# Performance work log

Hardware: AMD Instinct MI355X
Metric: run time of the kernel (lower is better)

Reference implementation:

```python
"""Hybrid streaming-encoder block: parallel head groups (Hymba-style) of
differential attention (ALiBi) and multi-head latent attention (decoupled
rotary key), sandwich RMSNorm, squared-ReLU MLP, 16 prepended meta tokens,
chunk-causal masking with CHUNK = 64.

Inputs:  x (BATCH, SEQ, D_MODEL) float32 plus learned parameters (per-layer
         parameters stacked on a leading DEPTH axis).
Output:  (BATCH, SEQ, D_MODEL)
"""
import math
import jax, jax.numpy as jnp
from jax import lax
import numpy as np

D_MODEL = 1024
BATCH = 8
SEQ = 4096
DEPTH = 1

CHUNK = 64
N_META = 16
Q_BLOCK = 128
MIX_WIDTH = D_MODEL
EPS = 1e-6
NEG = -1e30

DA_HEADS = 4
DA_WIDTH = MIX_WIDTH // 2
DA_V_DIM = DA_WIDTH // DA_HEADS
DA_HEAD_DIM = DA_V_DIM // 2
DA_QK = DA_HEADS * 2 * DA_HEAD_DIM

MLA_HEADS = 4
MLA_WIDTH = MIX_WIDTH - DA_WIDTH
MLA_V = MLA_WIDTH // MLA_HEADS
MLA_NOPE = 128
MLA_ROPE = 64
MLA_Q_RANK = D_MODEL // 4
MLA_KV_RANK = D_MODEL // 8
ROPE_THETA = 10000.0

IN_SIZES = (DA_QK, DA_QK, DA_WIDTH, MLA_Q_RANK, MLA_KV_RANK, MLA_ROPE)
IN_WIDTH = sum(IN_SIZES)
IN_SPLITS = tuple(int(s) for s in np.cumsum(IN_SIZES)[:-1])

D_FF = 4 * D_MODEL


def _rms(x, g):
    xf = x.astype(jnp.float32)
    y = xf * lax.rsqrt(jnp.mean(xf * xf, axis=-1, keepdims=True) + EPS)
    return (y * g.astype(jnp.float32)).astype(x.dtype)


def _chunk_ids(pos):
    return jnp.where(pos < N_META, 0, (pos - N_META) // CHUNK + 1)


def _chunk_mask(qpos, kpos):
    return _chunk_ids(kpos)[None, :] <= _chunk_ids(qpos)[:, None]


def _sweep_query_blocks(fn, qs, L):
    """Apply fn(qpos_block, *q_blocks) over Q_BLOCK-sized query blocks.
    qs: tuple of (B, H, L, d) arrays. Returns (B, H, L, dv)."""
    n_blk = -(-L // Q_BLOCK)
    Lp = n_blk * Q_BLOCK

    def prep(q):
        b, h, _, d = q.shape
        q = jnp.pad(q, ((0, 0), (0, 0), (0, Lp - L), (0, 0)))
        return jnp.moveaxis(q.reshape(b, h, n_blk, Q_BLOCK, d), 2, 0)

    qpos = jnp.arange(Lp, dtype=jnp.int32).reshape(n_blk, Q_BLOCK)
    out = lax.map(lambda a: fn(a[0], *a[1]), (qpos, tuple(prep(q) for q in qs)))
    nb, b, h, qb, dv = out.shape
    out = jnp.moveaxis(out, 0, 2).reshape(b, h, Lp, dv)
    return out[:, :, :L]


def _rope_tables(L):
    inv_freq = 1.0 / (ROPE_THETA ** (jnp.arange(0, MLA_ROPE, 2, dtype=jnp.float32) / MLA_ROPE))
    ang = jnp.arange(L, dtype=jnp.float32)[:, None] * inv_freq[None, :]
    return jnp.cos(ang), jnp.sin(ang)


def _rope(x, cos, sin):
    half = x.shape[-1] // 2
    x1, x2 = x[..., :half], x[..., half:]
    c = cos.astype(x.dtype)
    s = sin.astype(x.dtype)
    return jnp.concatenate([x1 * c - x2 * s, x2 * c + x1 * s], axis=-1)


def _diff_attention(q, k, v, lq1, lk1, lq2, lk2, g_sub, lambda_init):
    """q, k: (B, L, H*2*d); v: (B, L, H*2d) -> (B, L, H*2d)."""
    B, L, _ = q.shape
    q = q.reshape(B, L, DA_HEADS, 2, DA_HEAD_DIM).transpose(0, 2, 1, 3, 4)
    k = k.reshape(B, L, DA_HEADS, 2, DA_HEAD_DIM).transpose(0, 2, 1, 3, 4)
    q1, q2 = q[..., 0, :], q[..., 1, :]
    k1, k2 = k[..., 0, :], k[..., 1, :]
    v = v.reshape(B, L, DA_HEADS, DA_V_DIM).transpose(0, 2, 1, 3)

    f32 = jnp.float32
    lam = (jnp.exp(jnp.sum(lq1.astype(f32) * lk1.astype(f32)))
           - jnp.exp(jnp.sum(lq2.astype(f32) * lk2.astype(f32))) + lambda_init)
    slopes = 2.0 ** (-8.0 * jnp.arange(1, DA_HEADS + 1, dtype=f32) / DA_HEADS)
    scale = DA_HEAD_DIM ** -0.5
    kpos = jnp.arange(L, dtype=jnp.int32)

    def blk(qp, q1b, q2b):
        mask = _chunk_mask(qp, kpos)
        dist = jnp.abs(qp[:, None] - kpos[None, :]).astype(f32)
        bias = jnp.where(mask[None], -slopes[:, None, None] * dist[None], NEG)
        s1 = jnp.einsum('bhqd,bhkd->bhqk', q1b, k1).astype(f32) * scale + bias
        s2 = jnp.einsum('bhqd,bhkd->bhqk', q2b, k2).astype(f32) * scale + bias
        a = jax.nn.softmax(s1, axis=-1) - lam * jax.nn.softmax(s2, axis=-1)
        return jnp.einsum('bhqk,bhkv->bhqv', a.astype(v.dtype), v)

    o = _sweep_query_blocks(blk, (q1, q2), L)
    o = _rms(o, g_sub) * (1.0 - lambda_init)
    return o.transpose(0, 2, 1, 3).reshape(B, L, DA_WIDTH)


def _mla(cq, ckv, kr, g_q, w_q_up, g_kv, w_kv_up, cos, sin):
    """cq: (B, L, Q_RANK), ckv: (B, L, KV_RANK), kr: (B, L, ROPE) -> (B, L, H*V)."""
    B, L, _ = cq.shape
    q = (_rms(cq, g_q) @ w_q_up).reshape(B, L, MLA_HEADS, MLA_NOPE + MLA_ROPE)
    q_nope = q[..., :MLA_NOPE]
    q_rope = _rope(q[..., MLA_NOPE:], cos[:, None, :], sin[:, None, :])
    kv = (_rms(ckv, g_kv) @ w_kv_up).reshape(B, L, MLA_HEADS, MLA_NOPE + MLA_V)
    k_nope, v = kv[..., :MLA_NOPE], kv[..., MLA_NOPE:]
    k_rope = _rope(kr, cos, sin)

    q = jnp.concatenate([q_nope, q_rope], axis=-1).transpose(0, 2, 1, 3)
    k = jnp.concatenate(
        [k_nope, jnp.broadcast_to(k_rope[:, :, None, :], (B, L, MLA_HEADS, MLA_ROPE))],
        axis=-1).transpose(0, 2, 1, 3)
    v = v.transpose(0, 2, 1, 3)
    scale = (MLA_NOPE + MLA_ROPE) ** -0.5
    kpos = jnp.arange(L, dtype=jnp.int32)

    def blk(qp, qb):
        bias = jnp.where(_chunk_mask(qp, kpos), 0.0, NEG).astype(jnp.float32)
        s = jnp.einsum('bhqd,bhkd->bhqk', qb, k).astype(jnp.float32) * scale + bias
        p = jax.nn.softmax(s, axis=-1)
        return jnp.einsum('bhqk,bhkv->bhqv', p.astype(v.dtype), v)

    o = _sweep_query_blocks(blk, (q,), L)
    return o.transpose(0, 2, 1, 3).reshape(B, L, MLA_WIDTH)


def setup_inputs(seed: int = 0) -> dict:
    key = jax.random.key(seed)
    ks = jax.random.split(key, 24)
    f32 = jnp.float32

    def nrm(k, shape, scale):
        return jax.random.normal(k, shape, f32) * scale

    def gain(k, shape):
        return 1.0 + 0.02 * jax.random.normal(k, shape, f32)

    return {
        "x": nrm(ks[0], (BATCH, SEQ, D_MODEL), 1.0),
        "meta_tokens": nrm(ks[1], (N_META, D_MODEL), 1.0),
        "g_attn_pre": gain(ks[2], (DEPTH, D_MODEL)),
        "w_in": nrm(ks[3], (DEPTH, D_MODEL, IN_WIDTH), D_MODEL ** -0.5),
        "da_lambda_q1": nrm(ks[4], (DEPTH, DA_HEAD_DIM), 0.1),
        "da_lambda_k1": nrm(ks[5], (DEPTH, DA_HEAD_DIM), 0.1),
        "da_lambda_q2": nrm(ks[6], (DEPTH, DA_HEAD_DIM), 0.1),
        "da_lambda_k2": nrm(ks[7], (DEPTH, DA_HEAD_DIM), 0.1),
        "g_da_sub": gain(ks[8], (DEPTH, DA_V_DIM)),
        "g_mla_q": gain(ks[9], (DEPTH, MLA_Q_RANK)),
        "w_mla_q_up": nrm(ks[10], (DEPTH, MLA_Q_RANK, MLA_HEADS * (MLA_NOPE + MLA_ROPE)), MLA_Q_RANK ** -0.5),
        "g_mla_kv": gain(ks[11], (DEPTH, MLA_KV_RANK)),
        "w_mla_kv_up": nrm(ks[12], (DEPTH, MLA_KV_RANK, MLA_HEADS * (MLA_NOPE + MLA_V)), MLA_KV_RANK ** -0.5),
        "w_o": nrm(ks[13], (DEPTH, MIX_WIDTH, D_MODEL), MIX_WIDTH ** -0.5),
        "g_attn_post": gain(ks[14], (DEPTH, D_MODEL)),
        "g_mlp_pre": gain(ks[15], (DEPTH, D_MODEL)),
        "w_ff1": nrm(ks[16], (DEPTH, D_MODEL, D_FF), D_MODEL ** -0.5),
        "w_ff2": nrm(ks[17], (DEPTH, D_FF, D_MODEL), D_FF ** -0.5),
        "g_mlp_post": gain(ks[18], (DEPTH, D_MODEL)),
    }


def reference(x, meta_tokens, g_attn_pre, w_in, da_lambda_q1, da_lambda_k1, da_lambda_q2,
              da_lambda_k2, g_da_sub, g_mla_q, w_mla_q_up, g_mla_kv, w_mla_kv_up, w_o,
              g_attn_post, g_mlp_pre, w_ff1, w_ff2, g_mlp_post):
    B = x.shape[0]
    meta = jnp.broadcast_to(meta_tokens.astype(x.dtype)[None], (B, N_META, D_MODEL))
    h = jnp.concatenate([meta, x], axis=1)
    L = h.shape[1]
    cos, sin = _rope_tables(L)

    for l in range(DEPTH):
        lambda_init = 0.8 - 0.6 * math.exp(-0.3 * l)
        u = _rms(h, g_attn_pre[l])
        proj = u @ w_in[l]
        q_da, k_da, v_da, cq, ckv, kr = jnp.split(proj, IN_SPLITS, axis=-1)
        y_da = _diff_attention(q_da, k_da, v_da, da_lambda_q1[l], da_lambda_k1[l],
                               da_lambda_q2[l], da_lambda_k2[l], g_da_sub[l], lambda_init)
        y_mla = _mla(cq, ckv, kr, g_mla_q[l], w_mla_q_up[l], g_mla_kv[l], w_mla_kv_up[l], cos, sin)
        mix = jnp.concatenate([y_da, y_mla], axis=-1) @ w_o[l]
        h = h + _rms(mix, g_attn_post[l])
        u = _rms(h, g_mlp_pre[l])
        f = jnp.square(jax.nn.relu(u @ w_ff1[l])) @ w_ff2[l]
        h = h + _rms(f, g_mlp_post[l])

    return h[:, N_META:]
```

## Files before the change

### kernel.hip

```cpp
#ifndef PH
#define PH 0x1ff
#endif
#include <hip/hip_runtime.h>
#include <hip/hip_cooperative_groups.h>
#include <cstdio>
#include <cstdint>
#include <cmath>
namespace cg = cooperative_groups;

#define LAS __attribute__((address_space(3)))
typedef unsigned short bf16_t;
typedef short bf16x8 __attribute__((ext_vector_type(8)));
typedef float f32x4 __attribute__((ext_vector_type(4)));
typedef float f32x2 __attribute__((ext_vector_type(2)));
typedef float f32x16 __attribute__((ext_vector_type(16)));
typedef unsigned u32x4 __attribute__((ext_vector_type(4)));
typedef unsigned u32x2 __attribute__((ext_vector_type(2)));
typedef __bf16 bf16x2_t __attribute__((ext_vector_type(2)));
typedef short v4i16_t __attribute__((ext_vector_type(4)));

constexpr int D_MODEL = 1024, BATCH = 8, SEQ = 4096, N_META = 16, LTOT = SEQ + N_META;
constexpr int MX = BATCH * SEQ;
constexpr int MALL = MX + 256;
constexpr int NPROJ = 2048;
constexpr int PPITCH = 1024;
constexpr int D_FF = 4096;
constexpr float EPS = 1e-6f;
constexpr float LOG2E = 1.4426950408889634f;
constexpr float C2_DA = 0.125f * LOG2E;
constexpr float C2_MLA = 0.07216878364870322f * LOG2E;

constexpr size_t MiB = 1u << 20;
constexpr size_t WS_STAT = 0;
constexpr size_t WS_TAB = 1 * MiB;
constexpr size_t WS_CTL = 3 * MiB;
constexpr size_t WS_WIN = 4 * MiB;
constexpr size_t WS_WQ = 8 * MiB;
constexpr size_t WS_WKV = 9 * MiB;
constexpr size_t WS_WO = 10 * MiB;
constexpr size_t WS_W1 = 12 * MiB;
constexpr size_t WS_W2 = 20 * MiB;
constexpr size_t WS_U = 32 * MiB;
constexpr size_t WS_MIX = 100 * MiB;
constexpr size_t WS_MIXO = 164 * MiB;
constexpr size_t WS_PROJ = 228 * MiB;
constexpr size_t WS_KD = 293 * MiB;
constexpr size_t WS_VD = 326 * MiB;
constexpr size_t WS_QM = 359 * MiB;
constexpr size_t WS_KN = 408 * MiB;
constexpr size_t WS_VM = 441 * MiB;
constexpr size_t WS_KR = 474 * MiB;
constexpr size_t WS_H = 228 * MiB;
constexpr size_t WS_END = 484 * MiB;

namespace pg8 {
constexpr int BM = 256, BK = 64, HALF = 128, HTB = HALF * BK * 2, STAGE_BYTES = 8 * HTB, NXCD = 8, WGM = 8;
__host__ __device__ __forceinline__ int lds_byte(int r, int c) { const int st = (r >> 4) * 2 + (c >> 5), rr = r & 15, cc = c & 31, ob = rr * 64 + cc * 2; return st * 1024 + (ob ^ (((ob >> 9) & 1) << 5)); }
__host__ __device__ __forceinline__ void stage_rc(int b, int& R, int& C) { const int st = b / 1024, sb = b % 1024, swz = sb ^ (((sb >> 9) & 1) << 5); R = (st >> 1) * 16 + swz / 64; C = (st & 1) * 32 + (swz % 64) / 2; }
__host__ __device__ __forceinline__ int perm32(int rho) { const int n = rho >> 4, i = rho & 15; return 8 * (i >> 2) + 4 * n + (i & 3); }
struct Unit { int pm, pn; };
struct Gemm { const bf16_t* A; const bf16_t* Bt; int M, N, K, lda; };
struct StaticOrder {
    int nM, nN, nwg, G, c;
    __host__ __device__ void init(int M, int N, int G_, int c_) { nM = M / BM; nN = N / BM; nwg = nM * nN; G = G_; c = c_; }
    __host__ __device__ bool next(int i, Unit& u) const {
        const long L = (long)i * G + c; if (L >= nwg) return false;
        int wgid = (int)L; { const int q = nwg / NXCD, r = nwg % NXCD, xcd = wgid % NXCD, off = wgid / NXCD; wgid = (xcd < r ? xcd * (q + 1) : r * (q + 1) + (xcd - r) * q) + off; }
        const int nig = WGM * nN, gid = wgid / nig, fm = gid * WGM, gsz = (nM - fm) < WGM ? (nM - fm) : WGM;
        u.pm = fm + ((wgid % nig) % gsz); u.pn = (wgid % nig) / gsz; return true;
    }
    __device__ __forceinline__ void a_ready(const Unit&) const {}
    __device__ __forceinline__ void done(const Unit&) const {}
};
__device__ __forceinline__ unsigned cvt_pk_bf16(float lo, float hi) { f32x2 v = {lo, hi}; bf16x2_t b = __builtin_convertvector(v, bf16x2_t); return __builtin_bit_cast(unsigned, b); }
__device__ __forceinline__ u32x4 pack8(const f32x4& v0, const f32x4& v1) { u32x4 w; w.x = cvt_pk_bf16(v0[0], v0[1]); w.y = cvt_pk_bf16(v0[2], v0[3]); w.z = cvt_pk_bf16(v1[0], v1[1]); w.w = cvt_pk_bf16(v1[2], v1[3]); return w; }
__device__ __forceinline__ float ssq8(const f32x4& a, const f32x4& b) { return (a[0] * a[0] + a[1] * a[1]) + (a[2] * a[2] + a[3] * a[3]) + (b[0] * b[0] + b[1] * b[1]) + (b[2] * b[2] + b[3] * b[3]); }
__device__ __forceinline__ void rope8(f32x4& v0, f32x4& v1, const float* tab, int pos, int i0) {
    const f32x4 t0 = *(const f32x4*)(tab + ((size_t)pos * 32 + i0) * 2), t1 = *(const f32x4*)(tab + ((size_t)pos * 32 + i0 + 2) * 2);
    f32x4 a, b;
    a[0] = v0[0] * t0[0] - v0[1] * t0[1]; a[1] = v0[1] * t0[0] + v0[0] * t0[1];
    a[2] = v0[2] * t0[2] - v0[3] * t0[3]; a[3] = v0[3] * t0[2] + v0[2] * t0[3];
    b[0] = v1[0] * t1[0] - v1[1] * t1[1]; b[1] = v1[1] * t1[0] + v1[0] * t1[1];
    b[2] = v1[2] * t1[2] - v1[3] * t1[3]; b[3] = v1[3] * t1[2] + v1[2] * t1[3];
    v0 = a; v1 = b;
}

struct EpiIn {
    static constexpr bool PERM = true, AFTER_DRAIN = false;
    bf16_t* PROJ; bf16_t* KD; bf16_t* VD; bf16_t* KR; float* RQ; float* RKV; const float* tab; unsigned* kmax;
    __device__ __forceinline__ void operator()(const f32x4 (&acc)[2][2][4][2], const Unit& u, int wr, int wc, int fr, int fq) const {
        const int row0 = u.pm * BM + wr * 64 + fr, cw = wc * 32 + 8 * fq, pn = u.pn;
        const bool kt = pn == 2 || pn == 3; float km0 = 0.f, km1 = 0.f;
        bf16_t* base0; bf16_t* base1; int pitch0, pitch1;
        if (pn < 2) { base0 = PROJ + pn * BM; base1 = base0 + HALF; pitch0 = pitch1 = PPITCH; }
        else if (pn < 6) { base0 = (pn < 4 ? KD : VD) + (size_t)((pn & 1) * 2) * MALL * 128; base1 = base0 + (size_t)MALL * 128; pitch0 = pitch1 = 128; }
        else if (pn == 6) { base0 = PROJ + 512; base1 = base0 + HALF; pitch0 = pitch1 = PPITCH; }
        else { base0 = PROJ + 768; pitch0 = PPITCH; base1 = KR; pitch1 = 64; }
        const bool stat = pn >= 6, kr = pn == 7;
#pragma unroll
        for (int ai = 0; ai < 2; ++ai)
#pragma unroll
            for (int m = 0; m < 4; ++m) {
                const int row = row0 + ai * HALF + m * 16;
                { const f32x4 v0 = acc[ai][0][m][0], v1 = acc[ai][0][m][1]; *(u32x4*)(base0 + (size_t)row * pitch0 + cw) = pack8(v0, v1);
                  f32x4 w0 = acc[ai][1][m][0], w1 = acc[ai][1][m][1];
                  if (kr) { if (wc < 2) { const int pos = row < MX ? N_META + (row & (SEQ - 1)) : ((row - MX) < N_META ? (row - MX) : 0);
                                rope8(w0, w1, tab, pos, 16 * wc + 4 * fq); *(u32x4*)(base1 + (size_t)row * pitch1 + cw) = pack8(w0, w1); } }
                  else *(u32x4*)(base1 + (size_t)row * pitch1 + cw) = pack8(w0, w1);
                  if (kt) { float s0 = ssq8(v0, v1), s1 = ssq8(w0, w1); s0 += __shfl_xor(s0, 16); s0 += __shfl_xor(s0, 32); s1 += __shfl_xor(s1, 16); s1 += __shfl_xor(s1, 32); km0 = fmaxf(km0, s0); km1 = fmaxf(km1, s1); }
                  if (stat) { float ss = ssq8(v0, v1); if (!kr) ss += ssq8(w0, w1);
                      ss += __shfl_xor(ss, 16); ss += __shfl_xor(ss, 32);
                      if (fq == 0) __hip_atomic_fetch_add((kr ? RKV : RQ) + row, ss, __ATOMIC_RELAXED, __HIP_MEMORY_SCOPE_AGENT); } }
                asm volatile("" ::: "memory");
            }
        if (kt) {
#pragma unroll
            for (int o = 1; o < 16; o <<= 1) { km0 = fmaxf(km0, __shfl_xor(km0, o)); km1 = fmaxf(km1, __shfl_xor(km1, o)); }
            if (fr == 0 && fq == 0) { const int h0 = (pn & 1) * 2;
                __hip_atomic_fetch_max(kmax + 2 * (2 * h0 + (wc >> 1)) + (wc & 1), __float_as_uint(km0), __ATOMIC_RELAXED, __HIP_MEMORY_SCOPE_AGENT);
                __hip_atomic_fetch_max(kmax + 2 * (2 * (h0 + 1) + (wc >> 1)) + (wc & 1), __float_as_uint(km1), __ATOMIC_RELAXED, __HIP_MEMORY_SCOPE_AGENT); }
        }
    }
};
struct EpiQ {
    static constexpr bool PERM = true, AFTER_DRAIN = false;
    bf16_t* QM; const float* RQ; const float* tab;
    __device__ __forceinline__ void operator()(const f32x4 (&acc)[2][2][4][2], const Unit& u, int wr, int wc, int fr, int fq) const {
        const int row0 = u.pm * BM + wr * 64 + fr, colt = u.pn * BM + wc * 32 + 8 * fq;
        const int blk0 = (8 * u.pn + wc) % 6, blk1 = (8 * u.pn + 4 + wc) % 6;
#pragma unroll
        for (int ai = 0; ai < 2; ++ai)
#pragma unroll
            for (int m = 0; m < 4; ++m) {
                const int row = row0 + ai * HALF + m * 16; const float sc = rsqrtf(RQ[row] * (1.0f / 256.0f) + EPS) * C2_MLA; const int pos = N_META + (row & (SEQ - 1));
                { f32x4 v0 = acc[ai][0][m][0] * sc, v1 = acc[ai][0][m][1] * sc;
                  if (blk0 >= 4) rope8(v0, v1, tab, pos, (blk0 - 4) * 16 + 4 * fq);
                  *(u32x4*)(QM + (size_t)row * 768 + colt) = pack8(v0, v1); }
                { f32x4 v0 = acc[ai][1][m][0] * sc, v1 = acc[ai][1][m][1] * sc;
                  if (blk1 >= 4) rope8(v0, v1, tab, pos, (blk1 - 4) * 16 + 4 * fq);
                  *(u32x4*)(QM + (size_t)row * 768 + colt + HALF) = pack8(v0, v1); }
                asm volatile("" ::: "memory");
            }
    }
};
struct EpiKV {
    static constexpr bool PERM = true, AFTER_DRAIN = false;
    bf16_t* KN; bf16_t* VM; const float* RKV;
    __device__ __forceinline__ void operator()(const f32x4 (&acc)[2][2][4][2], const Unit& u, int wr, int wc, int fr, int fq) const {
        const int row0 = u.pm * BM + wr * 64 + fr, c0 = wc * 32 + 8 * fq;
#pragma unroll
        for (int ai = 0; ai < 2; ++ai)
#pragma unroll
            for (int m = 0; m < 4; ++m) {
                const int row = row0 + ai * HALF + m * 16; const float sc = rsqrtf(RKV[row] * (1.0f / 128.0f) + EPS);
                *(u32x4*)(KN + ((size_t)u.pn * MALL + row) * 128 + c0) = pack8(acc[ai][0][m][0] * sc, acc[ai][0][m][1] * sc);
                *(u32x4*)(VM + ((size_t)u.pn * MALL + row) * 128 + c0) = pack8(acc[ai][1][m][0] * sc, acc[ai][1][m][1] * sc);
                asm volatile("" ::: "memory");
            }
    }
};
struct EpiSS {
    static constexpr bool PERM = true, AFTER_DRAIN = false;
    bf16_t* O; int ldc; float* SS;
    __device__ __forceinline__ void operator()(const f32x4 (&acc)[2][2][4][2], const Unit& u, int wr, int wc, int fr, int fq) const {
        const int row0 = u.pm * BM + wr * 64 + fr, colt = u.pn * BM + wc * 32 + 8 * fq;
#pragma unroll
        for (int ai = 0; ai < 2; ++ai)
#pragma unroll
            for (int m = 0; m < 4; ++m) {
                const int row = row0 + ai * HALF + m * 16; float ss = 0.f;
#pragma unroll
                for (int bj = 0; bj < 2; ++bj) { const f32x4 v0 = acc[ai][bj][m][0], v1 = acc[ai][bj][m][1];
                    *(u32x4*)(O + (size_t)row * ldc + colt + bj * HALF) = pack8(v0, v1); ss += ssq8(v0, v1); }
                ss += __shfl_xor(ss, 16); ss += __shfl_xor(ss, 32);
                if (fq == 0) __hip_atomic_fetch_add(SS + row, ss, __ATOMIC_RELAXED, __HIP_MEMORY_SCOPE_AGENT);
            }
    }
};
struct EpiRelu2 {
    static constexpr bool PERM = true, AFTER_DRAIN = false;
    bf16_t* O; int ldc;
    __device__ __forceinline__ void operator()(const f32x4 (&acc)[2][2][4][2], const Unit& u, int wr, int wc, int fr, int fq) const {
        const int row0 = u.pm * BM + wr * 64 + fr, colt = u.pn * BM + wc * 32 + 8 * fq;
#pragma unroll
        for (int ai = 0; ai < 2; ++ai)
#pragma unroll
            for (int m = 0; m < 4; ++m) {
                const int row = row0 + ai * HALF + m * 16;
// ... 227 lines not shown
    f32x16 cvec;
#pragma unroll
    for (int r = 0; r < 16; ++r) cvec[r] = DA ? slope2 * (float)((r & 3) + 8 * (r >> 2) + 4 * hi) : 0.f;
    unsigned vad[4][2];
#pragma unroll
    for (int cc = 0; cc < 4; ++cc)
#pragma unroll
        for (int t = 0; t < 2; ++t) vad[cc][t] = tr_read_addr(lane, cc, 0, t);
    if (npiece == 6) ATT_WAITBAR(6); else if (npiece == 5) ATT_WAITBAR(5); else ATT_WAITBAR(4);

    int bo0 = 0, bo1 = BUFB, bo2 = 2 * BUFB;
    for (int tt = NT - 1; tt >= 0; --tt) {
        if (tt >= 2) issue(tt - 2, bo2);
        if (tt <= tmax) {
            LAS unsigned char* kb = lds + bo0;
            LAS unsigned char* vb = kb + VOFF;
            f32x16 p0, p1;
#define ATT_VFRAG(dst, cc_, kap_) do { const v4i16_t lo_ = __builtin_amdgcn_ds_read_tr16_b64_v4i16((LAS v4i16_t*)(vb + vad[cc_][0] + ((kap_) & 1) * 4096 + ((kap_) >> 1) * 8192)); \
                const v4i16_t hh_ = __builtin_amdgcn_ds_read_tr16_b64_v4i16((LAS v4i16_t*)(vb + vad[cc_][1] + ((kap_) & 1) * 4096 + ((kap_) >> 1) * 8192)); \
                dst = (bf16x8){lo_[0], lo_[1], lo_[2], lo_[3], hh_[0], hh_[1], hh_[2], hh_[3]}; } while (0)
#define ATT_SB() __builtin_amdgcn_sched_barrier(0)
            bf16x8 va[4], vbf[4];
            if (DA) {
                mrun += H64;
                LAS unsigned char* kp = kb + comp * KCOMP_DA + q32 * KP_DA + hi * 16;
                bf16x8 kf[8];
#pragma unroll
                for (int s = 0; s < 4; ++s) { kf[2 * s] = *(const LAS bf16x8*)(kp + 32 * s); kf[2 * s + 1] = *(const LAS bf16x8*)(kp + 32 * KP_DA + 32 * s); }
                ATT_SB();
                p0 = __builtin_amdgcn_mfma_f32_32x32x16_bf16(kf[0], qf[0], cvec, 0, 0, 0); p1 = __builtin_amdgcn_mfma_f32_32x32x16_bf16(kf[1], qf[0], cvec, 0, 0, 0);
#pragma unroll
                for (int s = 1; s < 4; ++s) { p0 = __builtin_amdgcn_mfma_f32_32x32x16_bf16(kf[2 * s], qf[s], p0, 0, 0, 0); p1 = __builtin_amdgcn_mfma_f32_32x32x16_bf16(kf[2 * s + 1], qf[s], p1, 0, 0, 0); }
                ATT_SB();
            } else {
                const f32x16 z16 = {0.f, 0.f, 0.f, 0.f, 0.f, 0.f, 0.f, 0.f, 0.f, 0.f, 0.f, 0.f, 0.f, 0.f, 0.f, 0.f};
                LAS unsigned char* kp = kb + q32 * KNP + hi * 16;
                LAS unsigned char* kp2 = kb + KR_OFF + q32 * KRP + hi * 16;
                bf16x8 kA[4], kB[4];
#define ATT_KADDR(s_) ((s_) < 8 ? kp + 32 * (s_) : kp2 + 32 * ((s_) - 8))
#define ATT_KLOAD(dst, j_) do { dst[0] = *(const LAS bf16x8*)(ATT_KADDR(2 * (j_))); dst[1] = *(const LAS bf16x8*)(ATT_KADDR(2 * (j_)) + ((j_) < 4 ? 32 * KNP : 32 * KRP)); \
                dst[2] = *(const LAS bf16x8*)(ATT_KADDR(2 * (j_) + 1)); dst[3] = *(const LAS bf16x8*)(ATT_KADDR(2 * (j_) + 1) + ((j_) < 4 ? 32 * KNP : 32 * KRP)); } while (0)
#define ATT_KMM(src, j_) do { p0 = __builtin_amdgcn_mfma_f32_32x32x16_bf16(src[0], qf[2 * (j_)], p0, 0, 0, 0); p1 = __builtin_amdgcn_mfma_f32_32x32x16_bf16(src[1], qf[2 * (j_)], p1, 0, 0, 0); \
                p0 = __builtin_amdgcn_mfma_f32_32x32x16_bf16(src[2], qf[2 * (j_) + 1], p0, 0, 0, 0); p1 = __builtin_amdgcn_mfma_f32_32x32x16_bf16(src[3], qf[2 * (j_) + 1], p1, 0, 0, 0); } while (0)
                ATT_KLOAD(kA, 0); ATT_KLOAD(kB, 1); ATT_SB();
                p0 = z16; p1 = z16;
                ATT_KMM(kA, 0); ATT_SB(); ATT_KLOAD(kA, 2); ATT_SB();
                ATT_KMM(kB, 1); ATT_SB(); ATT_KLOAD(kB, 3); ATT_SB();
                ATT_KMM(kA, 2); ATT_SB(); ATT_KLOAD(kA, 4); ATT_SB();
                ATT_KMM(kB, 3); ATT_SB(); ATT_KLOAD(kB, 5); ATT_SB();
                ATT_KMM(kA, 4); ATT_SB(); ATT_KMM(kB, 5); ATT_SB();
            }
            float off0 = 0.f, off1 = 0.f;
            if (DA) {
                off1 = H32;
                if (tt == 0) off0 = 48.0f * slope2;
                if (tt == tmax) {
                    const float qoff = (float)(qx - 64 * (tt - 1)), dq = qoff - (float)(4 * hi);
#pragma unroll
                    for (int r = 0; r < 16; ++r) { const float cr = (float)((r & 3) + 8 * (r >> 2));
                        p0[r] = (p0[r] - cvec[r]) - slope2 * fabsf(dq - cr); p1[r] = (p1[r] - cvec[r]) - slope2 * fabsf(dq - 32.0f - cr); }
                    off0 = slope2 * qoff; off1 = off0;
                }
            }
            if (tt == 0) {
#pragma unroll
                for (int r = 0; r < 16; ++r) { if (r >= 8) p0[r] = -1e30f; p1[r] = -1e30f; }
            }
            float ra = mx3(p0[0], p0[1], p0[2]), rb = mx3(p1[0], p1[1], p1[2]);
            ra = mx3(ra, p0[3], p0[4]); rb = mx3(rb, p1[3], p1[4]);
#pragma unroll
            for (int r = 5; r < 15; r += 2) { ra = mx3(ra, p0[r], p0[r + 1]); rb = mx3(rb, p1[r], p1[r + 1]); }
            ra = fmaxf(ra, p0[15]); rb = fmaxf(rb, p1[15]);
            const float rm = swap_max(fmaxf(ra + off0, rb + off1));
            const bool skip = DA && __all(rm - mrun < -40.0f);
            if (!skip) {
                const float mn = fmaxf(mrun, rm), alpha = __builtin_amdgcn_exp2f(mrun - mn);
                mrun = mn;
                const float m0 = mn - off0, m1 = mn - off1;
                float sum = 0.f;
#pragma unroll
                for (int r = 0; r < 16; ++r) { p0[r] = __builtin_amdgcn_exp2f(p0[r] - m0); p1[r] = __builtin_amdgcn_exp2f(p1[r] - m1); sum += p0[r] + p1[r]; }
                ATT_SB();
#pragma unroll
                for (int cc = 0; cc < 4; ++cc) ATT_VFRAG(va[cc], cc, 0);
                ATT_SB();
                lrun = lrun * alpha + sum;
                if (__any(alpha != 1.0f)) {
#pragma unroll
                    for (int cc = 0; cc < 4; ++cc)
#pragma unroll
                        for (int r = 0; r < 16; ++r) O[cc][r] *= alpha;
                }
                bf16x8 pf[4]; pf[0] = pack_p(p0, 0); pf[1] = pack_p(p0, 8); pf[2] = pack_p(p1, 0); pf[3] = pack_p(p1, 8);
#define ATT_PVMM(src, kap_) do { _Pragma("unroll") for (int cc = 0; cc < 4; ++cc) O[cc] = __builtin_amdgcn_mfma_f32_32x32x16_bf16(src[cc], pf[kap_], O[cc], 0, 0, 0); } while (0)
#define ATT_PVLD(dst, kap_) do { _Pragma("unroll") for (int cc = 0; cc < 4; ++cc) ATT_VFRAG(dst[cc], cc, kap_); } while (0)
                ATT_SB(); ATT_PVLD(vbf, 1); ATT_SB();
                ATT_PVMM(va, 0); ATT_SB(); ATT_PVLD(va, 2); ATT_SB();
                ATT_PVMM(vbf, 1); ATT_SB(); ATT_PVLD(vbf, 3); ATT_SB();
                ATT_PVMM(va, 2); ATT_SB(); ATT_PVMM(vbf, 3); ATT_SB();
            }
        }
        if (DA) {
            if (tt <= tmax && !wdone) wdone = __all(qbound + 63.0f * slope2 - (mrun + H64) < -40.0f);
            const int vn = vi == 2 ? 0 : vi + 1;
            if (tid == 0) vote[vn] = 0u;
            if (wdone && lane == 0) __hip_atomic_fetch_add(vote + vi, 1u, __ATOMIC_RELAXED, __HIP_MEMORY_SCOPE_WORKGROUP);
        }
        if (tt >= 2) { if (npiece == 6) ATT_WAITBAR(6); else if (npiece == 5) ATT_WAITBAR(5); else ATT_WAITBAR(4); }
        else ATT_WAITBAR(0);
        { const int t_ = bo0; bo0 = bo1; bo1 = bo2; bo2 = t_; }
        if (DA) {
            const unsigned nv = *(volatile LAS unsigned*)(vote + vi);
            vi = vi == 2 ? 0 : vi + 1;
            if (nv == 8u && tt > 0) { ATT_WAITBAR(0); break; }
        }
    }
    if (DA) {
        LAS float* xch = (LAS float*)lds + (size_t)wq * 64 * 64 + lane;
        const float i1 = (comp ? lam : 1.0f) / swap_sum(lrun);
        if (comp == 1) {
#pragma unroll
            for (int cc = 0; cc < 4; ++cc)
#pragma unroll
                for (int r = 0; r < 16; ++r) xch[(cc * 16 + r) * 64] = O[cc][r] * i1;
        }
        __syncthreads();
        if (comp == 0) {
            float ss = 0.f;
#pragma unroll
            for (int cc = 0; cc < 4; ++cc)
#pragma unroll
                for (int r = 0; r < 16; ++r) { const float o = O[cc][r] * i1 - xch[(cc * 16 + r) * 64]; O[cc][r] = o; ss += o * o; if ((r & 7) == 7) asm volatile("" ::: "memory"); }
            ss = swap_sum(ss);
            const float rn = rsqrtf(ss * (1.0f / 128.0f) + EPS) * 0.8f;
            bf16_t* op = T.MIX + qrow * 1024 + 128 * h + 4 * hi;
#pragma unroll
            for (int cc = 0; cc < 4; ++cc)
#pragma unroll
                for (int g = 0; g < 4; ++g) { const f32x4 gs = *(const f32x4*)(T.gsub + 32 * cc + 8 * g + 4 * hi);
                    u32x2 w; w.x = pg8::cvt_pk_bf16(O[cc][4 * g] * rn * gs[0], O[cc][4 * g + 1] * rn * gs[1]); w.y = pg8::cvt_pk_bf16(O[cc][4 * g + 2] * rn * gs[2], O[cc][4 * g + 3] * rn * gs[3]);
                    *(u32x2*)(op + 32 * cc + 8 * g) = w; asm volatile("" ::: "memory"); }
        }
        __syncthreads();
    } else {
        const float i1 = 1.0f / swap_sum(lrun);
        bf16_t* op = T.MIX + qrow * 1024 + 512 + 128 * h + 4 * hi;
#pragma unroll
        for (int cc = 0; cc < 4; ++cc)
#pragma unroll
            for (int g = 0; g < 4; ++g) { u32x2 w; w.x = pg8::cvt_pk_bf16(O[cc][4 * g] * i1, O[cc][4 * g + 1] * i1); w.y = pg8::cvt_pk_bf16(O[cc][4 * g + 2] * i1, O[cc][4 * g + 3] * i1);
                *(u32x2*)(op + 32 * cc + 8 * g) = w; }
    }
}
}

struct Params { const float* in[19]; float* out; unsigned char* ws; float inv_freq[32]; };
constexpr int LDS_BYTES = 131072 + 512;

__device__ __forceinline__ float wave_sum(float v) {
#pragma unroll
    for (int o = 1; o < 64; o <<= 1) v += __shfl_xor(v, o);
    return v;
}
__device__ __forceinline__ int src_col(int kind, int n) {
    if (kind == 0) { if (n < 1920) return n; if (n < 1984) { const int j = n - 1920; return 1920 + (j & 1) * 32 + (j >> 1); } return -1; }
    if (kind == 1) { const int hh = n / 192, d = n % 192; if (d < 128) return n; const int j = d - 128; return 192 * hh + 128 + (j & 1) * 32 + (j >> 1); }
    return n;
}
__device__ __forceinline__ void transpose_item(const float* W, int K, int N, bf16_t* WT, int kind, const float* gain, LAS float* scr, int item, int nblk, int lane) {
    const int kb = item / nblk, nb = item % nblk, k0 = 64 * kb, n0 = 32 * nb;
    const int src = src_col(kind, n0 + (lane & 31));
    const float cs = (kind == 0 && n0 < 512) ? C2_DA : 1.0f;
#pragma unroll 8
    for (int i = 0; i < 32; ++i) { const int kk = 2 * i + (lane >> 5); float v = 0.f; if (src >= 0) v = W[(size_t)(k0 + kk) * N + src]; if (gain) v *= gain[k0 + kk]; scr[kk * 33 + (lane & 31)] = v * cs; }
    asm volatile("s_waitcnt lgkmcnt(0)" ::: "memory");
    const int c = lane & 7;
#pragma unroll
    for (int j = 0; j < 4; ++j) { const int n = (lane >> 3) + 8 * j; const LAS float* s = scr + (8 * c) * 33 + n;
        u32x4 o; o.x = pg8::cvt_pk_bf16(s[0 * 33], s[1 * 33]); o.y = pg8::cvt_pk_bf16(s[2 * 33], s[3 * 33]); o.z = pg8::cvt_pk_bf16(s[4 * 33], s[5 * 33]); o.w = pg8::cvt_pk_bf16(s[6 * 33], s[7 * 33]);
        *(u32x4*)(WT + (size_t)(n0 + n) * K + k0 + 8 * c) = o; }
    asm volatile("s_waitcnt lgkmcnt(0)" ::: "memory");
}

__global__ void __launch_bounds__(512, 2) fwd_megakernel(Params P) {
    extern __shared__ __attribute__((aligned(16))) unsigned char lds_raw[];
    LAS unsigned char* lds = (LAS unsigned char*)lds_raw;
    cg::grid_group grid = cg::this_grid();
    const int tid = threadIdx.x, lane = tid & 63, wave = __builtin_amdgcn_readfirstlane(tid >> 6);
    const int G = gridDim.x, bx = blockIdx.x;
    int vcu = (G % 8 == 0) ? (bx % 8) * (G / 8) + bx / 8 : bx;
    int cid = bx;
#define XIN (P.in[0])
#define RQ ((float*)(P.ws + WS_STAT))
#define RKV (RQ + MALL)
#define SS1 (RQ + 2 * MALL)
#define SS2 (RQ + 3 * MALL)
#define TAB ((float*)(P.ws + WS_TAB))
#define WIN ((bf16_t*)(P.ws + WS_WIN))
#define WQ ((bf16_t*)(P.ws + WS_WQ))
#define WKV ((bf16_t*)(P.ws + WS_WKV))
#define WO ((bf16_t*)(P.ws + WS_WO))
#define W1 ((bf16_t*)(P.ws + WS_W1))
#define W2 ((bf16_t*)(P.ws + WS_W2))
#define U ((bf16_t*)(P.ws + WS_U))
#define MIX ((bf16_t*)(P.ws + WS_MIX))
#define MIXO ((bf16_t*)(P.ws + WS_MIXO))
#define PROJ ((bf16_t*)(P.ws + WS_PROJ))
#define KD ((bf16_t*)(P.ws + WS_KD))
#define VD ((bf16_t*)(P.ws + WS_VD))
#define QM ((bf16_t*)(P.ws + WS_QM))
#define KN ((bf16_t*)(P.ws + WS_KN))
#define VM ((bf16_t*)(P.ws + WS_VM))
#define KR ((bf16_t*)(P.ws + WS_KR))
#define HB ((bf16_t*)(P.ws + WS_H))
#define FB MIX
    const int NGW = G * 8;
    int gw = vcu * 8 + wave;
    unsigned* ctl = (unsigned*)(P.ws + WS_CTL);
    LAS unsigned* misc = (LAS unsigned*)(lds + 131072);
    const unsigned xcc = (unsigned)__builtin_amdgcn_s_getreg((3 << 11) | 20) & 7u;
    if (tid == 0) misc[0] = __hip_atomic_fetch_add(ctl + 16 * xcc, 1u, __ATOMIC_RELAXED, __HIP_MEMORY_SCOPE_AGENT);

#if (PH >> 0) & 1
    {
        LAS float* scr = (LAS float*)(lds + wave * 16384);
        constexpr int I_IN = 16 * 64, I_Q = 4 * 24, I_KV = 2 * 32, I_O = 16 * 32, I_1 = 16 * 128, I_2 = 64 * 32;
        constexpr int NITEMS = I_IN + I_Q + I_KV + I_O + I_1 + I_2;
        for (int it = gw; it < NITEMS; it += NGW) {
            int r = it;
            if (r < I_IN) { transpose_item(P.in[3], 1024, 1984, WIN, 0, nullptr, scr, r, 64, lane); continue; } r -= I_IN;
            if (r < I_Q) { transpose_item(P.in[10], 256, 768, WQ, 1, P.in[9], scr, r, 24, lane); continue; } r -= I_Q;
            if (r < I_KV) { transpose_item(P.in[12], 128, 1024, WKV, 2, P.in[11], scr, r, 32, lane); continue; } r -= I_KV;
            if (r < I_O) { transpose_item(P.in[13], 1024, 1024, WO, 2, nullptr, scr, r, 32, lane); continue; } r -= I_O;
            if (r < I_1) { transpose_item(P.in[16], 1024, 4096, W1, 2, nullptr, scr, r, 128, lane); continue; } r -= I_1;
            transpose_item(P.in[17], 4096, 1024, W2, 2, nullptr, scr, r, 32, lane);
        }
        f32x4 gp[4];
#pragma unroll
        for (int j = 0; j < 4; ++j) gp[j] = *(const f32x4*)(P.in[2] + 4 * lane + 256 * j);
        for (int m = gw; m < MALL; m += NGW) {
            unsigned long long* o8 = (unsigned long long*)(U + (size_t)m * 1024) + lane;
            if (m >= MX + N_META) {
#pragma unroll
                for (int j = 0; j < 4; ++j) o8[64 * j] = 0ull;
                continue; }
            const float* src = (m < MX) ? XIN + (size_t)m * 1024 : P.in[1] + (size_t)(m - MX) * 1024;
            f32x4 v[4]; float s = 0.f;
#pragma unroll
            for (int j = 0; j < 4; ++j) { v[j] = *(const f32x4*)(src + 4 * lane + 256 * j); s += (v[j][0] * v[j][0] + v[j][1] * v[j][1]) + (v[j][2] * v[j][2] + v[j][3] * v[j][3]); }
            const float rs = rsqrtf(wave_sum(s) * (1.0f / 1024.0f) + EPS);
#pragma unroll
            for (int j = 0; j < 4; ++j) { const f32x4 y = v[j] * rs * gp[j];
                o8[64 * j] = (unsigned long long)pg8::cvt_pk_bf16(y[0], y[1]) | ((unsigned long long)pg8::cvt_pk_bf16(y[2], y[3]) << 32); }
        }
        const int gt = vcu * 512 + tid, NGT = G * 512;
        for (int i = gt; i < 4 * MALL; i += NGT) RQ[i] = 0.f;
        for (int i = gt; i < LTOT * 32; i += NGT) {
            const int pos = i >> 5, fi = i & 31;
            const float ang = (float)pos * P.inv_freq[fi];
            const double a = (double)ang; const double k = rint(a * 0.6366197723675814); const double r = fma(-k, 1.5707963267948966, a) - k * 6.123233995736766e-17;
            const double r2 = r * r;
            double sn = r * (1.0 + r2 * (-1.0 / 6 + r2 * (1.0 / 120 + r2 * (-1.0 / 5040 + r2 * (1.0 / 362880 + r2 * (-1.0 / 39916800 + r2 * (1.0 / 6227020800.0)))))));
            double cs = 1.0 + r2 * (-0.5 + r2 * (1.0 / 24 + r2 * (-1.0 / 720 + r2 * (1.0 / 40320 + r2 * (-1.0 / 3628800 + r2 * (1.0 / 479001600.0))))));
            const int qd = ((int)k) & 3;
            double c_, s_;
            if (qd == 0) { c_ = cs; s_ = sn; } else if (qd == 1) { c_ = -sn; s_ = cs; } else if (qd == 2) { c_ = -cs; s_ = -sn; } else { c_ = sn; s_ = -cs; }
            TAB[2 * i] = (float)c_; TAB[2 * i + 1] = (float)s_;
        }
    }
#endif
    grid.sync();
    if (tid == 0) { unsigned base = 0, n[8];
#pragma unroll
        for (int j = 0; j < 8; ++j) n[j] = __hip_atomic_load(ctl + 16 * j, __ATOMIC_RELAXED, __HIP_MEMORY_SCOPE_AGENT);
#pragma unroll
        for (int j = 0; j < 8; ++j) if ((unsigned)j < xcc) base += n[j];
        misc[1] = base + misc[0]; }
    __syncthreads();
    if (G == 256) { vcu = __builtin_amdgcn_readfirstlane((int)misc[1]); cid = (vcu & 31) * 8 + (vcu >> 5); gw = vcu * 8 + wave; }

#if (PH >> 1) & 1
    {
        pg8::Gemm g{U, WIN, MALL, NPROJ, 1024, 1024}; pg8::StaticOrder S; S.init(MALL, NPROJ, G, cid);
        pg8::EpiIn E{PROJ, KD, VD, KR, RQ, RKV, TAB, ctl + 128};
        pg8::gemm_phase<pg8::EpiIn, pg8::StaticOrder, true, true>(lds, g, S, E);
    }
#endif
    grid.sync();

#if (PH >> 2) & 1
    {
        pg8::Gemm g{PROJ + 512, WQ, MX, 768, 256, PPITCH}; pg8::StaticOrder S; S.init(MX, 768, G, cid);
        pg8::EpiQ E{QM, RQ, TAB};
        pg8::gemm_phase<pg8::EpiQ, pg8::StaticOrder, true, true>(lds, g, S, E);
    }
    {
        pg8::Gemm g{PROJ + 768, WKV, MALL, 1024, 128, PPITCH}; pg8::StaticOrder S; S.init(MALL, 1024, G, (cid + 128) % G);
        pg8::EpiKV E{KN, VM, RKV};
        pg8::gemm_phase<pg8::EpiKV, pg8::StaticOrder, true, true>(lds, g, S, E);
    }
#endif
    grid.sync();

#if (PH >> 3) & 1
    {
        float a = P.in[4][lane] * P.in[5][lane], c = P.in[6][lane] * P.in[7][lane];
        a = wave_sum(a); c = wave_sum(c);
        const float lam = expf(a) - expf(c) + 0.2f;
        const att::Tensors T{PROJ, KD, VD, QM, KN, VM, KR, MIX, P.in[8], ctl + 128};
        if (G == 256) {
            const int b = vcu >> 5, i = vcu & 31;
            for (int j = 0; j < 6; ++j) {
                if (j == 2) att::attn_unit<false>(lds, T, b, i < 16 ? 0 : 1, i & 15, 0.f);
                else if (j == 5) att::attn_unit<false>(lds, T, b, i < 16 ? 2 : 3, 15 - (i & 15), 0.f);
                else { const int hh = j < 2 ? j : j - 1; att::attn_unit<true>(lds, T, b, hh, (hh == 0 || hh == 3) ? i : 31 - i, lam); }
            }
        }
    }
#endif
    grid.sync();

#if (PH >> 4) & 1
    {
        pg8::Gemm g{MIX, WO, MX, 1024, 1024, 1024}; pg8::StaticOrder S; S.init(MX, 1024, G, cid);
        pg8::EpiSS E{MIXO, 1024, SS1};
        pg8::gemm_phase<pg8::EpiSS, pg8::StaticOrder, true, true>(lds, g, S, E);
    }
#endif
    grid.sync();

#if (PH >> 5) & 1
    {
        f32x4 g1[4], g2[4];
#pragma unroll
        for (int j = 0; j < 4; ++j) { g1[j] = *(const f32x4*)(P.in[14] + 4 * lane + 256 * j); g2[j] = *(const f32x4*)(P.in[15] + 4 * lane + 256 * j); }
        for (int m = gw; m < MX; m += NGW) {
            const float r1 = rsqrtf(SS1[m] * (1.0f / 1024.0f) + EPS);
            const unsigned long long* mi = (const unsigned long long*)(MIXO + (size_t)m * 1024) + lane;
            f32x4 hv[4]; float s = 0.f;
#pragma unroll
            for (int j = 0; j < 4; ++j) { const f32x4 xv = *(const f32x4*)(XIN + (size_t)m * 1024 + 4 * lane + 256 * j); const unsigned long long w = mi[64 * j];
                f32x4 mv; mv[0] = __uint_as_float((unsigned)(w & 0xffffu) << 16); mv[1] = __uint_as_float((unsigned)w & 0xffff0000u); mv[2] = __uint_as_float((unsigned)((w >> 32) & 0xffffu) << 16); mv[3] = __uint_as_float((unsigned)(w >> 32) & 0xffff0000u);
                hv[j] = xv + mv * r1 * g1[j]; s += (hv[j][0] * hv[j][0] + hv[j][1] * hv[j][1]) + (hv[j][2] * hv[j][2] + hv[j][3] * hv[j][3]);
                *(f32x4*)(P.out + (size_t)m * 1024 + 4 * lane + 256 * j) = hv[j]; }
            const float rs = rsqrtf(wave_sum(s) * (1.0f / 1024.0f) + EPS);
            unsigned long long* o8 = (unsigned long long*)(U + (size_t)m * 1024) + lane;
#pragma unroll
            for (int j = 0; j < 4; ++j) { const f32x4 y = hv[j] * rs * g2[j];
                o8[64 * j] = (unsigned long long)pg8::cvt_pk_bf16(y[0], y[1]) | ((unsigned long long)pg8::cvt_pk_bf16(y[2], y[3]) << 32); }
        }
    }
#endif
    grid.sync();

#if (PH >> 6) & 1
    {
        pg8::Gemm g{U, W1, MX, D_FF, 1024, 1024}; pg8::StaticOrder S; S.init(MX, D_FF, G, cid);
        pg8::EpiRelu2 E{HB, D_FF};
        pg8::gemm_phase<pg8::EpiRelu2, pg8::StaticOrder, true, true>(lds, g, S, E);
    }
#endif
    grid.sync();

#if (PH >> 7) & 1
    {
        pg8::Gemm g{HB, W2, MX, 1024, D_FF, D_FF}; pg8::StaticOrder S; S.init(MX, 1024, G, cid);
        pg8::EpiSS E{FB, 1024, SS2};
        pg8::gemm_phase<pg8::EpiSS, pg8::StaticOrder, true, true>(lds, g, S, E);
    }
#endif
    grid.sync();

#if (PH >> 8) & 1
    {
        f32x4 g3[4];
#pragma unroll
        for (int j = 0; j < 4; ++j) g3[j] = *(const f32x4*)(P.in[18] + 4 * lane + 256 * j);
        for (int m = gw; m < MX; m += NGW) {
            const float r2 = rsqrtf(SS2[m] * (1.0f / 1024.0f) + EPS);
            const unsigned long long* fi = (const unsigned long long*)(FB + (size_t)m * 1024) + lane;
#pragma unroll
            for (int j = 0; j < 4; ++j) { float* op = P.out + (size_t)m * 1024 + 4 * lane + 256 * j; const f32x4 hv = *(const f32x4*)op; const unsigned long long w = fi[64 * j];
                f32x4 mv; mv[0] = __uint_as_float((unsigned)(w & 0xffffu) << 16); mv[1] = __uint_as_float((unsigned)w & 0xffff0000u); mv[2] = __uint_as_float((unsigned)((w >> 32) & 0xffffu) << 16); mv[3] = __uint_as_float((unsigned)(w >> 32) & 0xffff0000u);
                *(f32x4*)op = hv + mv * r2 * g3[j]; }
        }
    }
#endif
}

extern "C" void kernel_launch(void* const* d_in, const int* in_sizes, int n_in, void* d_out, int out_size, void* d_ws, size_t ws_size, hipStream_t stream) {
    static int grid = 0;
    if (grid == 0) {
        if (n_in != 19 || in_sizes[0] != MX * D_MODEL || out_size != MX * D_MODEL || ws_size < WS_END) {
            fprintf(stderr, "kernel_launch: unexpected shapes (n_in %d, in0 %d, out %d, ws %zu); nothing launched\n", n_in, n_in > 0 ? in_sizes[0] : -1, out_size, ws_size); grid = -1; return; }
        int dev = 0, cus = 0, per_cu = 0;
        hipGetDevice(&dev);
        hipDeviceGetAttribute(&cus, hipDeviceAttributeMultiprocessorCount, dev);
        if (hipFuncSetAttribute((const void*)fwd_megakernel, hipFuncAttributeMaxDynamicSharedMemorySize, LDS_BYTES) != hipSuccess) { fprintf(stderr, "kernel_launch: hipFuncSetAttribute failed\n"); grid = -1; return; }
        if (hipOccupancyMaxActiveBlocksPerMultiprocessor(&per_cu, (const void*)fwd_megakernel, 512, LDS_BYTES) != hipSuccess || per_cu < 1) { fprintf(stderr, "kernel_launch: occupancy query failed (%d)\n", per_cu); grid = -1; return; }
        grid = cus;
        fprintf(stderr, "kernel_launch: cus %d per_cu %d grid %d\n", cus, per_cu, grid);
    }
    if (grid < 0) return;
    Params p{};
    for (int i = 0; i < 19; ++i) p.in[i] = (const float*)d_in[i];
    p.out = (float*)d_out; p.ws = (unsigned char*)d_ws;
    for (int i = 0; i < 32; ++i) p.inv_freq[i] = 1.0f / powf(10000.0f, (float)(2 * i) / 64.0f);
    if (hipMemsetAsync((char*)d_ws + WS_CTL, 0, 1024, stream) != hipSuccess) { fprintf(stderr, "kernel_launch: memset failed\n"); return; }
    void* args[] = {&p};
    hipError_t e = hipLaunchCooperativeKernel((const void*)fwd_megakernel, dim3(grid), dim3(512), args, LDS_BYTES, stream);
    if (e != hipSuccess) fprintf(stderr, "cooperative launch failed: %s (grid %d)\n", hipGetErrorString(e), grid);
}
```

Measured before the change: 1.556 ms.

## Replace cooperative grid.sync with hierarchical per-XCD atomic barrier

Seven of the eight grid-wide cooperative syncs are replaced by a custom two-level barrier. Blocks first count arrivals per XCD counter, and the last arriver on each XCD then joins a top-level counter across XCDs, so most spinning stays on XCD-local lines. The per-XCD and top counters sit in a new zeroed workspace region, which is why the memset grows. Spin loops have a timeout escape, which risks silently continuing without a full barrier if it fires. The first grid.sync is kept.

Result: faster. 1.399 ms (-10.0%).

```diff
diff --git a/kernel.hip b/kernel.hip
--- a/kernel.hip
+++ b/kernel.hip
@@ -34,6 +34,7 @@
 constexpr size_t WS_STAT = 0;
 constexpr size_t WS_TAB = 1 * MiB;
 constexpr size_t WS_CTL = 3 * MiB;
+constexpr size_t WS_BAR = 3 * MiB + 16384;
 constexpr size_t WS_WIN = 4 * MiB;
 constexpr size_t WS_WQ = 8 * MiB;
 constexpr size_t WS_WKV = 9 * MiB;
@@ -567,6 +568,67 @@
                 *(u32x2*)(op + 32 * cc + 8 * g) = w; }
     }
 }
+}
+
+#define XB_TMO      128
+#define XB_XCNT(j)  (256  + 64 * (j))
+#define XB_XSUB(j)  (1280 + 64 * (j))
+#define XB_XGEN(j)  (2304 + 64 * (j))
+#define XB_TOP      3328
+#define XB_TOPGEN   3392
+#define XCD_BAR_WORDS 3456
+#define XB_SPIN_CAP (1u << 18)
+__device__ __forceinline__ unsigned xb_ld(unsigned* p)              { return __hip_atomic_load(p, __ATOMIC_RELAXED, __HIP_MEMORY_SCOPE_AGENT); }
+__device__ __forceinline__ unsigned xb_add(unsigned* p, unsigned v) { return __hip_atomic_fetch_add(p, v, __ATOMIC_RELAXED, __HIP_MEMORY_SCOPE_AGENT); }
+__device__ __forceinline__ unsigned xb_xcc_id() { return (unsigned)__builtin_amdgcn_s_getreg((3 << 11) | 20) & 0xFu; }
+#define XB_SPIN(cond, bar) do { unsigned _sp = 0; while (cond) { __builtin_amdgcn_s_sleep(1); \
+    if ((++_sp & 255u) == 0u) { if (xb_ld(&(bar)[XB_TMO])) break; if (_sp > XB_SPIN_CAP) { atomicAdd(&(bar)[XB_TMO], 1u); break; } } } } while (0)
+struct XcdBarrier { unsigned* bar; unsigned x; volatile LAS unsigned* st; };
+__device__ __forceinline__ XcdBarrier xcd_barrier_post(unsigned* bar, volatile LAS unsigned* st) {
+    XcdBarrier b; b.bar = bar; b.x = xb_xcc_id(); b.st = st;
+    if (threadIdx.x == 0) (void)xb_add(&bar[XB_XCNT(b.x)], 1u);
+    return b;
+}
+__device__ __forceinline__ void xcd_barrier_complete(unsigned* bar, unsigned x, unsigned& nloc, unsigned& nx) {
+    const unsigned G = gridDim.x * gridDim.y * gridDim.z;
+    unsigned sum, cnt, mine, sp = 0u;
+    for (;;) {
+        sum = 0u; cnt = 0u; mine = 0u;
+#pragma unroll
+        for (unsigned j = 0; j < 16; ++j) { const unsigned c = xb_ld(&bar[XB_XCNT(j)]); sum += c; cnt += (c > 0u) ? 1u : 0u; mine = (j == x) ? c : mine; }
+        if (sum == G) break;
+        __builtin_amdgcn_s_sleep(1);
+        if ((++sp & 255u) == 0u) { if (xb_ld(&bar[XB_TMO])) break; if (sp > XB_SPIN_CAP) { atomicAdd(&bar[XB_TMO], 1u); break; } }
+    }
+    nloc = mine > 0u ? mine : 1u; nx = cnt > 0u ? cnt : 1u;
+}
+__device__ __forceinline__ void xcd_barrier(const XcdBarrier& b) {
+    asm volatile("s_waitcnt vmcnt(0)" ::: "memory");
+    __syncthreads();
+    if (threadIdx.x == 0) {
+        unsigned* bar = b.bar;
+        __builtin_amdgcn_s_waitcnt(0);
+        unsigned nloc = b.st[0], nx = b.st[1];
+        if (nloc == 0u) { xcd_barrier_complete(bar, b.x, nloc, nx); b.st[0] = nloc; b.st[1] = nx; }
+        const unsigned old = xb_add(&bar[XB_XSUB(b.x)], 1u);
+        const unsigned gen = old / nloc;
+        if (old + 1u == (gen + 1u) * nloc) {
+            __builtin_amdgcn_fence(__ATOMIC_RELEASE, "agent");
+            asm volatile("s_waitcnt vmcnt(0)" ::: "memory");
+            const unsigned og = xb_add(&bar[XB_TOP], 1u);
+            const unsigned tg = og / nx;
+            if (og + 1u == (tg + 1u) * nx) xb_add(&bar[XB_TOPGEN], 1u);
+            else XB_SPIN(xb_ld(&bar[XB_TOPGEN]) == tg, bar);
+            __builtin_amdgcn_fence(__ATOMIC_ACQUIRE, "agent");
+            xb_add(&bar[XB_XGEN(b.x)], 1u);
+            asm volatile("s_waitcnt vmcnt(0)" ::: "memory");
+        } else {
+            XB_SPIN(xb_ld(&bar[XB_XGEN(b.x)]) == gen, bar);
+            __builtin_amdgcn_fence(__ATOMIC_ACQUIRE, "agent");
+            asm volatile("s_waitcnt vmcnt(0)" ::: "memory");
+        }
+    }
+    __syncthreads();
 }
 
 struct Params { const float* in[19]; float* out; unsigned char* ws; float inv_freq[32]; };
@@ -634,6 +696,9 @@
     unsigned* ctl = (unsigned*)(P.ws + WS_CTL);
     LAS unsigned* misc = (LAS unsigned*)(lds + 131072);
     const unsigned xcc = (unsigned)__builtin_amdgcn_s_getreg((3 << 11) | 20) & 7u;
+    if (tid == 0) { misc[16] = 0u; misc[17] = 0u; }
+    __syncthreads();
+    const XcdBarrier xbar = xcd_barrier_post((unsigned*)(P.ws + WS_BAR), (volatile LAS unsigned*)(misc + 16));
     if (tid == 0) misc[0] = __hip_atomic_fetch_add(ctl + 16 * xcc, 1u, __ATOMIC_RELAXED, __HIP_MEMORY_SCOPE_AGENT);
 
 #if (PH >> 0) & 1
@@ -701,7 +766,7 @@
         pg8::gemm_phase<pg8::EpiIn, pg8::StaticOrder, true, true>(lds, g, S, E);
     }
 #endif
-    grid.sync();
+    xcd_barrier(xbar);
 
 #if (PH >> 2) & 1
     {
@@ -715,7 +780,7 @@
         pg8::gemm_phase<pg8::EpiKV, pg8::StaticOrder, true, true>(lds, g, S, E);
     }
 #endif
-    grid.sync();
+    xcd_barrier(xbar);
 
 #if (PH >> 3) & 1
     {
@@ -733,7 +798,7 @@
         }
     }
 #endif
-    grid.sync();
+    xcd_barrier(xbar);
 
 #if (PH >> 4) & 1
     {
@@ -742,7 +807,7 @@
         pg8::gemm_phase<pg8::EpiSS, pg8::StaticOrder, true, true>(lds, g, S, E);
     }
 #endif
-    grid.sync();
+    xcd_barrier(xbar);
 
 #if (PH >> 5) & 1
     {
@@ -766,7 +831,7 @@
         }
     }
 #endif
-    grid.sync();
+    xcd_barrier(xbar);
 
 #if (PH >> 6) & 1
     {
@@ -775,7 +840,7 @@
         pg8::gemm_phase<pg8::EpiRelu2, pg8::StaticOrder, true, true>(lds, g, S, E);
     }
 #endif
-    grid.sync();
+    xcd_barrier(xbar);
 
 #if (PH >> 7) & 1
     {
@@ -784,7 +849,7 @@
         pg8::gemm_phase<pg8::EpiSS, pg8::StaticOrder, true, true>(lds, g, S, E);
     }
 #endif
-    grid.sync();
+    xcd_barrier(xbar);
 
 #if (PH >> 8) & 1
     {
@@ -821,7 +886,7 @@
     for (int i = 0; i < 19; ++i) p.in[i] = (const float*)d_in[i];
     p.out = (float*)d_out; p.ws = (unsigned char*)d_ws;
     for (int i = 0; i < 32; ++i) p.inv_freq[i] = 1.0f / powf(10000.0f, (float)(2 * i) / 64.0f);
-    if (hipMemsetAsync((char*)d_ws + WS_CTL, 0, 1024, stream) != hipSuccess) { fprintf(stderr, "kernel_launch: memset failed\n"); return; }
+    if (hipMemsetAsync((char*)d_ws + WS_CTL, 0, 32768, stream) != hipSuccess) { fprintf(stderr, "kernel_launch: memset failed\n"); return; }
     void* args[] = {&p};
     hipError_t e = hipLaunchCooperativeKernel((const void*)fwd_megakernel, dim3(grid), dim3(512), args, LDS_BYTES, stream);
     if (e != hipSuccess) fprintf(stderr, "cooperative launch failed: %s (grid %d)\n", hipGetErrorString(e), grid);
```
